# Kernel tuning notes

Hardware: AMD Instinct MI355X
Metric: run time of the kernel (lower is better)

Reference implementation:

```python
"""Hybrid chunk-causal streaming-encoder trunk (YOCO-style dual path).

Layers 0..N_A_LAYERS-1: pre-RMSNorm S5 diagonal state-space mixer (64 groups of 16
channels, each driving a 64-dim complex-diagonal MIMO state, ZOH discretised,
associative scan over positions, Re(C s) + D u, GELU, GLU), then a SwiGLU FFN.
After the last S5 layer (including its FFN) one shared K/V is computed: RMSNorm,
then a single projection to [K1 | K2 | V] with partial rotary on K1/K2.
Layers N_A_LAYERS..DEPTH-1: pre-RMSNorm differential attention (own queries Q1/Q2,
learned lambda, per-head RMSNorm, (1 - lambda_init) scale, output projection)
reading the shared K/V under the block-causal chunk mask, then a SwiGLU FFN.
Final RMSNorm.

Input  x: (BATCH, SEQ, D_MODEL) float32.  Output: (BATCH, SEQ, D_MODEL).
"""
import math
import jax, jax.numpy as jnp
from jax import lax

D_MODEL = 1024
BATCH = 1
SEQ = 16384
DEPTH = 2

CHUNK = 64
N_A_LAYERS = DEPTH // 2
N_B_LAYERS = DEPTH - N_A_LAYERS
SSM_GROUP = 16
N_GROUPS = D_MODEL // SSM_GROUP
SSM_STATE = 64
DT_MIN = 1e-3
DT_MAX = 1e-1
N_HEADS = 8
HEAD_DIM = 64
V_DIM = 2 * HEAD_DIM
ROT_DIM = HEAD_DIM // 4
ROPE_THETA = 500000.0
Q_BLOCK = 128
LAMBDA_INIT_STD = 0.1
FFN_HIDDEN = ((8 * D_MODEL + 3 * 256 - 1) // (3 * 256)) * 256
EPS = 1e-6


def rmsnorm(x, g):
    xf = x.astype(jnp.float32)
    xf = xf * lax.rsqrt(jnp.mean(xf * xf, axis=-1, keepdims=True) + EPS)
    return (xf * g.astype(jnp.float32)).astype(x.dtype)


def apply_partial_rope(x, pos):
    half = ROT_DIM // 2
    inv_freq = ROPE_THETA ** (-jnp.arange(half, dtype=jnp.float32) * 2.0 / ROT_DIM)
    ang = pos.astype(jnp.float32)[:, None] * inv_freq[None, :]
    cos = jnp.cos(ang)[None, :, None, :]
    sin = jnp.sin(ang)[None, :, None, :]
    xf = x.astype(jnp.float32)
    x1 = xf[..., :half]
    x2 = xf[..., half:ROT_DIM]
    rest = xf[..., ROT_DIM:]
    return jnp.concatenate([x1 * cos - x2 * sin, x2 * cos + x1 * sin, rest], axis=-1)


def swiglu(hn, w1, w3, w2):
    return (jax.nn.silu(hn @ w1) * (hn @ w3)) @ w2


def _cdiag_combine(e1, e2):
    a1r, a1i, b1r, b1i = e1
    a2r, a2i, b2r, b2i = e2
    return (a2r * a1r - a2i * a1i,
            a2r * a1i + a2i * a1r,
            a2r * b1r - a2i * b1i + b2r,
            a2r * b1i + a2i * b1r + b2i)


def s5_mixer(u, lam_re, lam_im, log_dt, b_re, b_im, c_re, c_im, d_skip, w_glu):
    f32 = jnp.float32
    bsz, L, _ = u.shape
    uf = u.astype(f32)
    lr, li = lam_re.astype(f32), lam_im.astype(f32)
    dt = jnp.exp(log_dt.astype(f32))[:, None]
    mag = jnp.exp(lr * dt)
    abar_re, abar_im = mag * jnp.cos(li * dt), mag * jnp.sin(li * dt)
    nr, ni = abar_re - 1.0, abar_im
    den = lr * lr + li * li
    fr = (nr * lr + ni * li) / den
    fi = (ni * lr - nr * li) / den
    br, bi = b_re.astype(f32), b_im.astype(f32)
    bb_re = fr[..., None] * br - fi[..., None] * bi
    bb_im = fr[..., None] * bi + fi[..., None] * br
    ug = uf.reshape(bsz, L, N_GROUPS, SSM_GROUP)
    bu_re = jnp.einsum('blgc,gpc->blgp', ug, bb_re)
    bu_im = jnp.einsum('blgc,gpc->blgp', ug, bb_im)
    a_re = jnp.broadcast_to(abar_re, bu_re.shape)
    a_im = jnp.broadcast_to(abar_im, bu_im.shape)
    _, _, s_re, s_im = lax.associative_scan(_cdiag_combine, (a_re, a_im, bu_re, bu_im), axis=1)
    y = (jnp.einsum('blgp,gcp->blgc', s_re, c_re.astype(f32))
         - jnp.einsum('blgp,gcp->blgc', s_im, c_im.astype(f32)))
    y = y.reshape(bsz, L, D_MODEL) + d_skip.astype(f32) * uf
    z = jax.nn.gelu(y)
    za, zb = jnp.split(z @ w_glu.astype(f32), 2, axis=-1)
    return (za * jax.nn.sigmoid(zb)).astype(u.dtype)


def shared_kv(h, kv_norm_g, w_kv, pos):
    bsz, L, _ = h.shape
    kv = rmsnorm(h, kv_norm_g) @ w_kv
    hk = N_HEADS * HEAD_DIM
    k1 = kv[..., :hk].reshape(bsz, L, N_HEADS, HEAD_DIM)
    k2 = kv[..., hk:2 * hk].reshape(bsz, L, N_HEADS, HEAD_DIM)
    v = kv[..., 2 * hk:].reshape(bsz, L, N_HEADS, V_DIM).astype(jnp.float32)
    return apply_partial_rope(k1, pos), apply_partial_rope(k2, pos), v


def diff_attention(hn, k1, k2, v, w_q, lq1, lk1, lq2, lk2, subln_g, w_o, lam_init, pos):
    f32 = jnp.float32
    bsz, L, _ = hn.shape
    hq = N_HEADS * HEAD_DIM
    q = hn @ w_q
    q1 = apply_partial_rope(q[..., :hq].reshape(bsz, L, N_HEADS, HEAD_DIM), pos)
    q2 = apply_partial_rope(q[..., hq:].reshape(bsz, L, N_HEADS, HEAD_DIM), pos)
    lam = (jnp.exp(jnp.sum(lq1.astype(f32) * lk1.astype(f32)))
           - jnp.exp(jnp.sum(lq2.astype(f32) * lk2.astype(f32))) + lam_init)
    nblk = L // Q_BLOCK
    q1b = q1.reshape(bsz, nblk, Q_BLOCK, N_HEADS, HEAD_DIM).transpose(1, 0, 2, 3, 4)
    q2b = q2.reshape(bsz, nblk, Q_BLOCK, N_HEADS, HEAD_DIM).transpose(1, 0, 2, 3, 4)
    qpos = pos.reshape(nblk, Q_BLOCK)
    k_chunk = pos // CHUNK
    scale = HEAD_DIM ** -0.5

    def block(args):
        q1c, q2c, qp = args
        mask = (k_chunk[None, :] <= (qp // CHUNK)[:, None])[None, None]
        s1 = jnp.einsum('bqhd,bkhd->bhqk', q1c, k1) * scale
        s2 = jnp.einsum('bqhd,bkhd->bhqk', q2c, k2) * scale
        p1 = jax.nn.softmax(jnp.where(mask, s1, -jnp.inf), axis=-1)
        p2 = jax.nn.softmax(jnp.where(mask, s2, -jnp.inf), axis=-1)
        return jnp.einsum('bhqk,bkhe->bqhe', p1 - lam * p2, v)

    o = lax.map(block, (q1b, q2b, qpos))
    o = o.transpose(1, 0, 2, 3, 4).reshape(bsz, L, N_HEADS, V_DIM)
    o = rmsnorm(o, subln_g) * (1.0 - lam_init)
    return o.reshape(bsz, L, N_HEADS * V_DIM).astype(hn.dtype) @ w_o


def setup_inputs(seed: int = 0) -> dict:
    key = jax.random.key(seed)
    ks = jax.random.split(key, 32)
    f32 = jnp.float32
    D, F, G, P, C = D_MODEL, FFN_HIDDEN, N_GROUPS, SSM_STATE, SSM_GROUP
    nrm = lambda k, shape, s: jax.random.normal(k, shape, f32) * s
    x = jax.random.normal(ks[0], (BATCH, SEQ, D), f32)
    norm_mix_g = 1.0 + nrm(ks[1], (DEPTH, D), 0.02)
    norm_ffn_g = 1.0 + nrm(ks[2], (DEPTH, D), 0.02)
    ffn_w1 = nrm(ks[3], (DEPTH, D, F), D ** -0.5)
    ffn_w3 = nrm(ks[4], (DEPTH, D, F), D ** -0.5)
    ffn_w2 = nrm(ks[5], (DEPTH, F, D), F ** -0.5)
    ssm_lam_re = -0.5 + nrm(ks[6], (N_A_LAYERS, G, P), 0.01)
    ssm_lam_im = math.pi * jnp.arange(P, dtype=f32)[None, None, :] + nrm(ks[7], (N_A_LAYERS, G, P), 0.01)
    ssm_log_dt = jax.random.uniform(ks[8], (N_A_LAYERS, G), f32, math.log(DT_MIN), math.log(DT_MAX))
    ssm_b_re = nrm(ks[9], (N_A_LAYERS, G, P, C), (0.5 / C) ** 0.5)
    ssm_b_im = nrm(ks[10], (N_A_LAYERS, G, P, C), (0.5 / C) ** 0.5)
    ssm_c_re = nrm(ks[11], (N_A_LAYERS, G, C, P), (0.5 / P) ** 0.5)
    ssm_c_im = nrm(ks[12], (N_A_LAYERS, G, C, P), (0.5 / P) ** 0.5)
    ssm_d = nrm(ks[13], (N_A_LAYERS, D), 1.0)
    ssm_w_glu = nrm(ks[14], (N_A_LAYERS, D, 2 * D), D ** -0.5)
    kv_norm_g = 1.0 + nrm(ks[15], (D,), 0.02)
    w_kv = nrm(ks[16], (D, 2 * N_HEADS * HEAD_DIM + N_HEADS * V_DIM), D ** -0.5)
    attn_w_q = nrm(ks[17], (N_B_LAYERS, D, 2 * N_HEADS * HEAD_DIM), D ** -0.5)
    attn_lq1 = nrm(ks[18], (N_B_LAYERS, HEAD_DIM), LAMBDA_INIT_STD)
    attn_lk1 = nrm(ks[19], (N_B_LAYERS, HEAD_DIM), LAMBDA_INIT_STD)
    attn_lq2 = nrm(ks[20], (N_B_LAYERS, HEAD_DIM), LAMBDA_INIT_STD)
    attn_lk2 = nrm(ks[21], (N_B_LAYERS, HEAD_DIM), LAMBDA_INIT_STD)
    attn_subln_g = 1.0 + nrm(ks[22], (N_B_LAYERS, V_DIM), 0.02)
    attn_w_o = nrm(ks[23], (N_B_LAYERS, N_HEADS * V_DIM, D), (N_HEADS * V_DIM) ** -0.5)
    final_norm_g = 1.0 + nrm(ks[24], (D,), 0.02)
    return {"x": x, "norm_mix_g": norm_mix_g, "norm_ffn_g": norm_ffn_g,
            "ffn_w1": ffn_w1, "ffn_w3": ffn_w3, "ffn_w2": ffn_w2,
            "ssm_lam_re": ssm_lam_re, "ssm_lam_im": ssm_lam_im, "ssm_log_dt": ssm_log_dt,
            "ssm_b_re": ssm_b_re, "ssm_b_im": ssm_b_im, "ssm_c_re": ssm_c_re, "ssm_c_im": ssm_c_im,
            "ssm_d": ssm_d, "ssm_w_glu": ssm_w_glu, "kv_norm_g": kv_norm_g, "w_kv": w_kv,
            "attn_w_q": attn_w_q, "attn_lq1": attn_lq1, "attn_lk1": attn_lk1,
            "attn_lq2": attn_lq2, "attn_lk2": attn_lk2, "attn_subln_g": attn_subln_g,
            "attn_w_o": attn_w_o, "final_norm_g": final_norm_g}


def reference(x, norm_mix_g, norm_ffn_g, ffn_w1, ffn_w3, ffn_w2,
              ssm_lam_re, ssm_lam_im, ssm_log_dt, ssm_b_re, ssm_b_im, ssm_c_re, ssm_c_im,
              ssm_d, ssm_w_glu, kv_norm_g, w_kv,
              attn_w_q, attn_lq1, attn_lk1, attn_lq2, attn_lk2, attn_subln_g, attn_w_o,
              final_norm_g):
    L = x.shape[1]
    pos = jnp.arange(L, dtype=jnp.int32)
    h = x
    k1 = k2 = v = None
    for l in range(DEPTH):
        hn = rmsnorm(h, norm_mix_g[l])
        if l < N_A_LAYERS:
            h = h + s5_mixer(hn, ssm_lam_re[l], ssm_lam_im[l], ssm_log_dt[l],
                             ssm_b_re[l], ssm_b_im[l], ssm_c_re[l], ssm_c_im[l],
                             ssm_d[l], ssm_w_glu[l])
        else:
            if l == N_A_LAYERS:
                k1, k2, v = shared_kv(h, kv_norm_g, w_kv, pos)
            j = l - N_A_LAYERS
            lam_init = 0.8 - 0.6 * math.exp(-0.3 * l)
            h = h + diff_attention(hn, k1, k2, v, attn_w_q[j], attn_lq1[j], attn_lk1[j],
                                   attn_lq2[j], attn_lk2[j], attn_subln_g[j], attn_w_o[j],
                                   lam_init, pos)
        h = h + swiglu(rmsnorm(h, norm_ffn_g[l]), ffn_w1[l], ffn_w3[l], ffn_w2[l])
    return rmsnorm(h, final_norm_g)
```

## Files before the change

kernel.hip:

```cpp
#include <hip/hip_runtime.h>
#include <hip/hip_cooperative_groups.h>
#include <stdint.h>
#include <string.h>
#include <stdio.h>
namespace cg = cooperative_groups;

typedef unsigned short bf16_t;
typedef short bf16x8 __attribute__((ext_vector_type(8)));
typedef float f32x16 __attribute__((ext_vector_type(16)));
typedef float f32x4 __attribute__((ext_vector_type(4)));
typedef float f32x2 __attribute__((ext_vector_type(2)));
typedef unsigned u32x4 __attribute__((ext_vector_type(4)));
typedef unsigned u32x2 __attribute__((ext_vector_type(2)));

#define L_SEQ 16384
#define DM 1024
#define FFN 2816
#define NTHREADS 512
#ifndef REP_ATTN
#define REP_ATTN 1
#endif
#ifndef REP_UP
#define REP_UP 1
#endif
#define LDS_BYTES 131072
#define EPSV 1e-6f
#define LAM_INIT 0.35550906759096927f
#define QSCALE 0.18033688011112042f

static constexpr size_t MiB = 1024ull * 1024ull;
static constexpr size_t OFF_WGLU = 0;
static constexpr size_t OFF_WUP0 = 4 * MiB;
static constexpr size_t OFF_WDN0 = 15 * MiB;
static constexpr size_t OFF_WKVQ = 20 * MiB + MiB / 2;
static constexpr size_t OFF_WO = 26 * MiB + MiB / 2;
static constexpr size_t OFF_WUP1 = 28 * MiB + MiB / 2;
static constexpr size_t OFF_WDN1 = 39 * MiB + MiB / 2;
static constexpr size_t OFF_SSQ = 45 * MiB;
static constexpr size_t OFF_A64 = 49 * MiB;
static constexpr size_t OFF_BAR = 49 * MiB + MiB / 2;
static constexpr size_t OFF_A = 50 * MiB;
static constexpr size_t OFF_HN0 = OFF_A;
static constexpr size_t OFF_Z = OFF_A + 32 * MiB;
static constexpr size_t OFF_ACT = OFF_A;
static constexpr size_t OFF_K1 = OFF_A;
static constexpr size_t OFF_K2 = OFF_A + 16 * MiB;
static constexpr size_t OFF_VT = OFF_A + 32 * MiB;
static constexpr size_t OFF_Q1 = OFF_A + 64 * MiB;
static constexpr size_t OFF_Q2 = OFF_A + 80 * MiB;
static constexpr size_t OFF_B = 146 * MiB;
static constexpr size_t OFF_KT = OFF_B;
static constexpr size_t OFF_W1 = OFF_B + 4 * MiB;
static constexpr size_t OFF_W3 = OFF_B + 20 * MiB;
static constexpr size_t OFF_SLOC = OFF_B + 36 * MiB;
static constexpr size_t OFF_SPREV = OFF_B + 44 * MiB;
static constexpr size_t OFF_HB = OFF_B;
static constexpr size_t OFF_ON = OFF_B + 32 * MiB;
// ... 31 lines not shown
    int tid = get_tid(wave_s);
    const int lane = tid & 63;
    const int wn = wave_s >> 2, wm = wave_s & 3;
    const int lr = lane & 31, h = lane >> 5;
    const int nk0 = nk0_ * 2, nk1 = nk1_ * 2, nk = nk0 + nk1;
    const int cch = (lane & 3) ^ ((lane >> 4) & 3);
    const int row0 = wave_s * 32 + (lane >> 2);
    f32x16 acc[4][2];
#pragma unroll
    for (int a = 0; a < 4; ++a)
#pragma unroll
        for (int b = 0; b < 2; ++b)
#pragma unroll
            for (int r = 0; r < 16; ++r) acc[a][b][r] = 0.f;
    auto issue = [&](int t) {
        const bool first = t < nk0;
        const bf16_t* W = first ? s0.W : s1.W; const bf16_t* X = first ? s0.X : s1.X;
        const long wrs = first ? s0.wrs : s1.wrs, xrs = first ? s0.xrs : s1.xrs;
        const long wkhi = first ? s0.wkhi : s1.wkhi, xkhi = first ? s0.xkhi : s1.xkhi;
        const int kt = first ? t : t - nk0;
        const long kc = kt * 2 + (cch >> 1);
        const bf16_t* wp = W + (long)row0 * wrs + kc * wkhi + (cch & 1) * 8;
        const bf16_t* xp = X + (long)row0 * xrs + kc * xkhi + (cch & 1) * 8;
        char* st = lds + (t & 3) * 32768 + wave_s * 2048;
        __builtin_amdgcn_global_load_lds((const unsigned*)wp, (__attribute__((address_space(3))) unsigned*)(st), 16, 0, 0);
        __builtin_amdgcn_global_load_lds((const unsigned*)(wp + 16 * wrs), (__attribute__((address_space(3))) unsigned*)(st + 1024), 16, 0, 0);
        __builtin_amdgcn_global_load_lds((const unsigned*)xp, (__attribute__((address_space(3))) unsigned*)(st + 16384), 16, 0, 0);
        __builtin_amdgcn_global_load_lds((const unsigned*)(xp + 16 * xrs), (__attribute__((address_space(3))) unsigned*)(st + 16384 + 1024), 16, 0, 0);
    };
    const int sw = (lr >> 2) & 3;
    const int aoff = (wn * 128 + lr) * 64, boff = 16384 + (wm * 64 + lr) * 64;
    const int ch0 = ((0 + h) ^ sw) << 4, ch1 = ((2 + h) ^ sw) << 4;
    bf16x8 a0[4], b0[2], a1[4], b1[2];
    asm volatile("s_waitcnt vmcnt(0)" ::: "memory");
    issue(0); issue(1); issue(2); issue(3);
    asm volatile("s_waitcnt vmcnt(12)" ::: "memory");
    __builtin_amdgcn_s_barrier(); asm volatile("" ::: "memory");
#pragma unroll
    for (int nb = 0; nb < 4; ++nb) a0[nb] = *(const bf16x8*)(lds + aoff + nb * 2048 + ch0);
#pragma unroll
    for (int mb = 0; mb < 2; ++mb) b0[mb] = *(const bf16x8*)(lds + boff + mb * 2048 + ch0);
    for (int t = 0; t < nk; ++t) {
        const char* st = lds + (t & 3) * 32768;
#pragma unroll
        for (int nb = 0; nb < 4; ++nb) a1[nb] = *(const bf16x8*)(st + aoff + nb * 2048 + ch1);
#pragma unroll
        for (int mb = 0; mb < 2; ++mb) b1[mb] = *(const bf16x8*)(st + boff + mb * 2048 + ch1);
#pragma unroll
        for (int nb = 0; nb < 4; ++nb)
#pragma unroll
            for (int mb = 0; mb < 2; ++mb) acc[nb][mb] = __builtin_amdgcn_mfma_f32_32x32x16_bf16(a0[nb], b0[mb], acc[nb][mb], 0, 0, 0);
        const int rem = nk - 1 - t;
        if (rem >= 3) asm volatile("s_waitcnt vmcnt(8)" ::: "memory");
        else if (rem == 2) asm volatile("s_waitcnt vmcnt(4)" ::: "memory");
        else asm volatile("s_waitcnt vmcnt(0)" ::: "memory");
        asm volatile("s_waitcnt lgkmcnt(0)" ::: "memory");
        __builtin_amdgcn_s_barrier(); asm volatile("" ::: "memory");
        if (t + 4 < nk) issue(t + 4);
        if (t + 1 < nk) {
            const char* sn = lds + ((t + 1) & 3) * 32768;
#pragma unroll
            for (int nb = 0; nb < 4; ++nb) a0[nb] = *(const bf16x8*)(sn + aoff + nb * 2048 + ch0);
#pragma unroll
            for (int mb = 0; mb < 2; ++mb) b0[mb] = *(const bf16x8*)(sn + boff + mb * 2048 + ch0);
        }
#pragma unroll
        for (int nb = 0; nb < 4; ++nb)
#pragma unroll
            for (int mb = 0; mb < 2; ++mb) acc[nb][mb] = __builtin_amdgcn_mfma_f32_32x32x16_bf16(a1[nb], b1[mb], acc[nb][mb], 0, 0, 0);
    }
    TileCtx c; c.wn = wn; c.wm = wm; c.lane = lane;
    epi(acc, c);
}

__device__ __forceinline__ float rstd_from(const float* ssq, int npart, int token) {
    float s = 0.f;
    for (int i = 0; i < npart; ++i) s += ssq[(size_t)i * L_SEQ + token];
    return rsqrtf(s * (1.0f / DM) + EPSV);
}

struct EpiSloc {
    float* dst;
    __device__ __forceinline__ void operator()(f32x16 (&acc)[4][2], const TileCtx& c) const {
        if (c.wn != 0) return;
        const int lr = c.lane & 31, h = c.lane >> 5;
#pragma unroll
        for (int mb = 0; mb < 2; ++mb) { const int m = c.wm * 64 + mb * 32 + lr;
#pragma unroll
            for (int nb = 0; nb < 4; ++nb)
#pragma unroll
                for (int rq = 0; rq < 4; ++rq) { const int n = nb * 32 + rq * 8 + 4 * h;
                    f32x4 v = {acc[nb][mb][4 * rq], acc[nb][mb][4 * rq + 1], acc[nb][mb][4 * rq + 2], acc[nb][mb][4 * rq + 3]};
                    *(f32x4*)(dst + (size_t)m * 128 + n) = v; } }
    }
};

struct EpiS5 {
    const bf16_t* hn0; const float* dskip; bf16_t* z; int g; int n0;
    __device__ __forceinline__ void operator()(f32x16 (&acc)[4][2], const TileCtx& c) const {
        const int lr = c.lane & 31, h = c.lane >> 5;
#pragma unroll
        for (int mb = 0; mb < 2; ++mb) { const int j = c.wm * 64 + mb * 32 + lr;
            u32x2 uu[16];
#pragma unroll
            for (int q = 0; q < 16; ++q) { const int n = n0 + c.wn * 128 + (q >> 2) * 32 + (q & 3) * 8 + 4 * h; uu[q] = *(const u32x2*)(hn0 + (size_t)(j * 64 + (n >> 4)) * DM + g * 16 + (n & 15)); }
            asm volatile("" ::: "memory");
#pragma unroll
            for (int q = 0; q < 16; ++q) { const int nb = q >> 2, rq = q & 3; const int n = n0 + c.wn * 128 + nb * 32 + rq * 8 + 4 * h; const int t = n >> 4, cc = n & 15;
                const size_t off = (size_t)(j * 64 + t) * DM + g * 16 + cc; const f32x4 d4 = *(const f32x4*)(dskip + g * 16 + cc);
                const float y0 = acc[nb][mb][4 * rq] + d4[0] * bf_lo(uu[q][0]), y1 = acc[nb][mb][4 * rq + 1] + d4[1] * bf_hi(uu[q][0]);
                const float y2 = acc[nb][mb][4 * rq + 2] + d4[2] * bf_lo(uu[q][1]), y3 = acc[nb][mb][4 * rq + 3] + d4[3] * bf_hi(uu[q][1]);
                u32x2 o; o[0] = pk_bf16(gelu_tanh(y0), gelu_tanh(y1)); o[1] = pk_bf16(gelu_tanh(y2), gelu_tanh(y3));
                *(u32x2*)(z + off) = o; }
            asm volatile("" ::: "memory"); }
    }
};

struct EpiGlu {
    const float* x; float* out; bf16_t* hb; float* ssq; int n0, m0;
    __device__ __forceinline__ void operator()(f32x16 (&acc)[4][2], const TileCtx& c) const {
        const int lr = c.lane & 31, h = c.lane >> 5;
#pragma unroll
        for (int mb = 0; mb < 2; ++mb) { const int m = m0 + c.wm * 64 + mb * 32 + lr; float s = 0.f;
            const size_t rowoff = (size_t)m * DM + ((n0 + c.wn * 128) >> 1) + 4 * h;
            f32x4 xv[8];
#pragma unroll
            for (int q = 0; q < 8; ++q) xv[q] = *(const f32x4*)(x + rowoff + (q >> 1) * 16 + (q & 1) * 8);
            asm volatile("" ::: "memory");
#pragma unroll
            for (int q = 0; q < 8; ++q) { const int nb = q >> 1, rg = q & 1; const size_t off = rowoff + nb * 16 + rg * 8; f32x4 o;
#pragma unroll
                for (int e = 0; e < 4; ++e) { o[e] = xv[q][e] + acc[nb][mb][rg * 8 + e] * sigmoidf_(acc[nb][mb][rg * 8 + 4 + e]); s += o[e] * o[e]; }
                *(f32x4*)(out + off) = o; u32x2 b; b[0] = pk_bf16(o[0], o[1]); b[1] = pk_bf16(o[2], o[3]); *(u32x2*)(hb + off) = b; }
            asm volatile("" ::: "memory");
            s += __shfl_xor(s, 32);
            if (h == 0) ssq[(size_t)((n0 >> 8) * 2 + c.wn) * L_SEQ + m] = s; }
    }
};

struct EpiUp {
    const float* ssq; int npart; bf16_t* act; int n0, m0;
    __device__ __forceinline__ void operator()(f32x16 (&acc)[4][2], const TileCtx& c) const {
        const int lr = c.lane & 31, h = c.lane >> 5;
#pragma unroll
        for (int mb = 0; mb < 2; ++mb) { const int m = m0 + c.wm * 64 + mb * 32 + lr; const float rs = rstd_from(ssq, npart, m);
#pragma unroll
            for (int nb = 0; nb < 4; ++nb)
#pragma unroll
                for (int rg = 0; rg < 2; ++rg) { const int f = ((n0 + c.wn * 128 + nb * 32) >> 1) + rg * 8 + 4 * h; float o[4];
#pragma unroll
                    for (int e = 0; e < 4; ++e) { const float a = acc[nb][mb][rg * 8 + e] * rs, b = acc[nb][mb][rg * 8 + 4 + e] * rs; o[e] = a * sigmoidf_(a) * b; }
                    u32x2 bb; bb[0] = pk_bf16(o[0], o[1]); bb[1] = pk_bf16(o[2], o[3]); *(u32x2*)(act + (size_t)m * FFN + f) = bb; } }
    }
};

struct EpiRes {
    float* out; bf16_t* hb; float* ssq; int n0, m0;
    __device__ __forceinline__ void operator()(f32x16 (&acc)[4][2], const TileCtx& c) const {
        const int lr = c.lane & 31, h = c.lane >> 5;
#pragma unroll
        for (int mb = 0; mb < 2; ++mb) { const int m = m0 + c.wm * 64 + mb * 32 + lr; float s = 0.f;
            const size_t rowoff = (size_t)m * DM + n0 + c.wn * 128 + 4 * h;
#pragma unroll
            for (int np = 0; np < 2; ++np) {
                f32x4 o[8];
#pragma unroll
                for (int q = 0; q < 8; ++q) o[q] = *(const f32x4*)(out + rowoff + (np * 2 + (q >> 2)) * 32 + (q & 3) * 8);
                asm volatile("" ::: "memory");
#pragma unroll
                for (int q = 0; q < 8; ++q) { const int nb = np * 2 + (q >> 2), rq = q & 3; const size_t off = rowoff + nb * 32 + rq * 8;
#pragma unroll
                    for (int e = 0; e < 4; ++e) { o[q][e] += acc[nb][mb][4 * rq + e]; s += o[q][e] * o[q][e]; }
                    *(f32x4*)(out + off) = o[q];
                    if (hb) { u32x2 b; b[0] = pk_bf16(o[q][0], o[q][1]); b[1] = pk_bf16(o[q][2], o[q][3]); *(u32x2*)(hb + off) = b; } }
                asm volatile("" ::: "memory");
            }
            s += __shfl_xor(s, 32);
            if (h == 0) ssq[(size_t)((n0 >> 8) * 2 + c.wn) * L_SEQ + m] = s; }
    }
};

struct EpiKvq {
    const float* ssq; int npart; char* ws; int n0, m0;
    __device__ __forceinline__ void operator()(f32x16 (&acc)[4][2], const TileCtx& c) const {
        const int lr = c.lane & 31, h = c.lane >> 5;
        const bool isV = (n0 >= 1024 && n0 < 2048);
#pragma unroll
        for (int mb = 0; mb < 2; ++mb) { const int m = m0 + c.wm * 64 + mb * 32 + lr; const float rs = rstd_from(ssq, npart, m);
            if (isV) {
                const int mp = (m & ~12) | ((m & 4) << 1) | ((m & 8) >> 1);
                bf16_t* vt = (bf16_t*)(ws + OFF_VT);
#pragma unroll
                for (int nb = 0; nb < 4; ++nb)
#pragma unroll
                    for (int r = 0; r < 16; ++r) { const int nl = n0 - 1024 + c.wn * 128 + nb * 32 + (r & 3) + 8 * (r >> 2) + 4 * h;
                        vt[(size_t)nl * L_SEQ + mp] = (bf16_t)(pk_bf16(acc[nb][mb][r] * rs, 0.f) & 0xffffu); }
            } else {
                size_t base; int nl;
                if (n0 < 512) { base = OFF_K1; nl = n0; } else if (n0 < 1024) { base = OFF_K2; nl = n0 - 512; } else if (n0 < 2560) { base = OFF_Q1; nl = n0 - 2048; } else { base = OFF_Q2; nl = n0 - 2560; }
                bf16_t* dst = (bf16_t*)(ws + base);
                float cs[4], sn[4];
#pragma unroll
                for (int e = 0; e < 4; ++e) { const int i = 4 * h + e;
                    const float invf = (i == 0) ? 1.0f : (i == 1) ? 0.19391188f : (i == 2) ? 0.037601817f : (i == 3) ? 0.0072914392f : (i == 4) ? 0.0014142136f : (i == 5) ? 0.00027423282f : (i == 6) ? 5.3176997e-05f : 1.0311653e-05f;
                    const float ang = (float)m * invf; double rev = (double)ang * 0.15915494309189535; rev -= rint(rev); const float fr = (float)rev;
                    cs[e] = __builtin_amdgcn_cosf(fr); sn[e] = __builtin_amdgcn_sinf(fr); }
#pragma unroll
                for (int nb = 0; nb < 4; ++nb) {
                    const int nn = nl + c.wn * 128 + nb * 32; const int head = nn >> 6, d0 = nn & 63;
                    float v[16];
#pragma unroll
                    for (int r = 0; r < 16; ++r) v[r] = acc[nb][mb][r] * rs;
                    if (d0 == 0) {
#pragma unroll
                        for (int e = 0; e < 4; ++e) { const float x1 = v[e], x2 = v[4 + e]; v[e] = x1 * cs[e] - x2 * sn[e]; v[4 + e] = x2 * cs[e] + x1 * sn[e]; }
                    }
#pragma unroll
                    for (int rq = 0; rq < 4; ++rq) { u32x2 b; b[0] = pk_bf16(v[4 * rq], v[4 * rq + 1]); b[1] = pk_bf16(v[4 * rq + 2], v[4 * rq + 3]);
                        *(u32x2*)(dst + ((size_t)head * L_SEQ + m) * 64 + d0 + rq * 8 + 4 * h) = b; }
                }
            } }
// ... 103 lines not shown
#pragma unroll
        for (int i = 0; i < 4; ++i) { v[i] = *(const f32x4*)(p.x + (size_t)row * DM + lane * 4 + 256 * i); s += v[i][0] * v[i][0] + v[i][1] * v[i][1] + v[i][2] * v[i][2] + v[i][3] * v[i][3]; }
#pragma unroll
        for (int o = 32; o >= 1; o >>= 1) s += __shfl_xor(s, o);
        const float rs = rsqrtf(s * (1.0f / DM) + EPSV);
#pragma unroll
        for (int i = 0; i < 4; ++i) { const f32x4 g = *(const f32x4*)(p.norm_mix_g + lane * 4 + 256 * i);
            u32x2 o; o[0] = pk_bf16(v[i][0] * rs * g[0], v[i][1] * rs * g[1]); o[1] = pk_bf16(v[i][2] * rs * g[2], v[i][3] * rs * g[3]);
            *(u32x2*)(hn0 + (size_t)row * DM + lane * 4 + 256 * i) = o; }
    }
}

__device__ __forceinline__ void attn_item(const int wave_s, const Params& p, int head, int qb, float lam, char* lds) {
    int tid = get_tid(wave_s); asm volatile("" : "+v"(tid));
    const int lane = tid & 63, wid = tid >> 6;
    const int mp = wid >> 2, g = wid & 3;
    const int lr = lane & 31, h = lane >> 5, sw = (lane >> 1) & 7;
    const bf16_t* K1 = (const bf16_t*)(p.ws + OFF_K1) + (size_t)head * L_SEQ * 64;
    const bf16_t* K2 = (const bf16_t*)(p.ws + OFF_K2) + (size_t)head * L_SEQ * 64;
    const bf16_t* VT = (const bf16_t*)(p.ws + OFF_VT) + (size_t)head * 128 * L_SEQ;
    const bf16_t* Q = (const bf16_t*)(p.ws + (mp ? OFF_Q2 : OFF_Q1)) + (size_t)head * L_SEQ * 64;
    const int q0 = qb * 128 + g * 32;
    bf16x8 qf[4];
#pragma unroll
    for (int s = 0; s < 4; ++s) qf[s] = *(const bf16x8*)(Q + (size_t)(q0 + lr) * 64 + 16 * s + 8 * h);
    const int nkt = 2 * qb + 2;
    const int my_last = 2 * qb + (g >> 1);
    f32x16 O[4];
#pragma unroll
    for (int e = 0; e < 4; ++e)
#pragma unroll
        for (int r = 0; r < 16; ++r) O[e][r] = 0.f;
    float m_run = -1e30f, l_run = 0.f;
    const int r0 = tid >> 3, c8 = tid & 7;
    const int kofs = r0 * 128 + ((c8 ^ ((r0 >> 1) & 7)) << 4);
    u32x4 sk1, sk2, sv0, sv1;
    auto gload = [&](int kt) {
        sk1 = *(const u32x4*)(K1 + (size_t)(kt * 64 + r0) * 64 + c8 * 8);
        sk2 = *(const u32x4*)(K2 + (size_t)(kt * 64 + r0) * 64 + c8 * 8);
        sv0 = *(const u32x4*)(VT + (size_t)r0 * L_SEQ + kt * 64 + c8 * 8);
        sv1 = *(const u32x4*)(VT + (size_t)(r0 + 64) * L_SEQ + kt * 64 + c8 * 8);
    };
    auto lstore = [&](int buf) {
        char* b = lds + buf * 32768 + kofs;
        *(u32x4*)(b) = sk1; *(u32x4*)(b + 8192) = sk2; *(u32x4*)(b + 16384) = sv0; *(u32x4*)(b + 16384 + 8192) = sv1;
    };
    gload(0); lstore(0); __syncthreads();
    for (int kt = 0; kt < nkt; ++kt) {
        if (kt + 1 < nkt) gload(kt + 1);
        if (kt <= my_last) {
            const char* kb_ = lds + (kt & 1) * 32768 + mp * 8192 + lr * 128;
            const char* vb_ = lds + (kt & 1) * 32768 + 16384 + lr * 128;
            f32x16 S[2];
#pragma unroll
            for (int kb = 0; kb < 2; ++kb) {
#pragma unroll
                for (int r = 0; r < 16; ++r) S[kb][r] = 0.f;
#pragma unroll
                for (int s = 0; s < 4; ++s) { const bf16x8 kf = *(const bf16x8*)(kb_ + kb * 4096 + (((2 * s + h) ^ sw) << 4));
                    S[kb] = __builtin_amdgcn_mfma_f32_32x32x16_bf16(kf, qf[s], S[kb], 0, 0, 0); }
            }
            float mt = S[0][0];
#pragma unroll
            for (int r = 1; r < 16; ++r) mt = fmaxf(mt, S[0][r]);
#pragma unroll
            for (int r = 0; r < 16; ++r) mt = fmaxf(mt, S[1][r]);
            mt = fmaxf(mt, __shfl_xor(mt, 32));
            const bool need = mt > m_run + 8.0f;
            if (__any(need)) {
                const float mnew = need ? mt : m_run;
                const float alpha = fast_exp2(m_run - mnew);
                m_run = mnew; l_run *= alpha;
#pragma unroll
                for (int e = 0; e < 4; ++e)
#pragma unroll
                    for (int r = 0; r < 16; ++r) O[e][r] *= alpha;
            }
            float ls = 0.f;
            bf16x8 pf[2][2];
#pragma unroll
            for (int kb = 0; kb < 2; ++kb)
#pragma unroll
                for (int s = 0; s < 2; ++s) { float e_[8];
#pragma unroll
                    for (int j = 0; j < 8; ++j) { e_[j] = fast_exp2(S[kb][8 * s + j] - m_run); ls += e_[j]; }
                    u32x4 pk; pk[0] = pk_bf16(e_[0], e_[1]); pk[1] = pk_bf16(e_[2], e_[3]); pk[2] = pk_bf16(e_[4], e_[5]); pk[3] = pk_bf16(e_[6], e_[7]);
                    pf[kb][s] = __builtin_bit_cast(bf16x8, pk); }
            l_run += ls;
#pragma unroll
            for (int kb = 0; kb < 2; ++kb)
#pragma unroll
                for (int s = 0; s < 2; ++s)
#pragma unroll
                    for (int e = 0; e < 4; ++e) { const bf16x8 vf = *(const bf16x8*)(vb_ + e * 4096 + (((4 * kb + 2 * s + h) ^ sw) << 4));
                        O[e] = __builtin_amdgcn_mfma_f32_32x32x16_bf16(vf, pf[kb][s], O[e], 0, 0, 0); }
        }
        if (kt + 1 < nkt) lstore((kt + 1) & 1);
        __syncthreads();
    }
    const float lt = l_run + __shfl_xor(l_run, 32);
    const float inv = fast_rcp(lt) * (mp ? lam : 1.0f);
    float* ex = (float*)lds;
    if (mp == 1) {
#pragma unroll
        for (int e = 0; e < 4; ++e)
#pragma unroll
            for (int r = 0; r < 16; ++r) ex[((g * 4 + e) * 16 + r) * 64 + lane] = O[e][r] * inv;
    }
    __syncthreads();
    if (mp == 0) {
        float ss = 0.f;
#pragma unroll
        for (int e = 0; e < 4; ++e)
#pragma unroll
            for (int r = 0; r < 16; ++r) { const float o = O[e][r] * inv - ex[((g * 4 + e) * 16 + r) * 64 + lane]; O[e][r] = o; ss += o * o; }
        ss += __shfl_xor(ss, 32);
        const float rs = rsqrtf(ss * (1.0f / 128.0f) + EPSV) * (1.0f - LAM_INIT);
        bf16_t* on = (bf16_t*)(p.ws + OFF_ON) + (size_t)(q0 + lr) * DM + head * 128;
#pragma unroll
        for (int e = 0; e < 4; ++e)
#pragma unroll
            for (int rq = 0; rq < 4; ++rq) { const int ee = e * 32 + rq * 8 + 4 * h; const f32x4 gg = *(const f32x4*)(p.subln_g + ee);
                u32x2 b; b[0] = pk_bf16(O[e][4 * rq] * rs * gg[0], O[e][4 * rq + 1] * rs * gg[1]); b[1] = pk_bf16(O[e][4 * rq + 2] * rs * gg[2], O[e][4 * rq + 3] * rs * gg[3]);
                *(u32x2*)(on + ee) = b; }
    }
    __syncthreads();
}


__device__ __forceinline__ void gbar(const int wave_s, unsigned* ctr, unsigned target) {
    __syncthreads();
    if (get_tid(wave_s) == 0) {
// ... 3 lines not shown
        while (__hip_atomic_load(ctr, __ATOMIC_RELAXED, __HIP_MEMORY_SCOPE_AGENT) < target) __builtin_amdgcn_s_sleep(2);
        __builtin_amdgcn_fence(__ATOMIC_ACQUIRE, "agent");
        asm volatile("s_waitcnt vmcnt(0)" ::: "memory");
    }
    __syncthreads();
}


__device__ __forceinline__ bool tile_map(int r, int bid, int nb, int NT, int& nt, int& mt) {
    if (nb == 256) {
        const int x = bid & 7, li = bid >> 3, q = li + 32 * r;
        if (q >= 8 * NT) return false;
        const int mi = q & 3, rest = q >> 2, mg = rest / NT;
        nt = rest - mg * NT; mt = x * 8 + mg * 4 + mi; return true;
    }
    const int t = bid + r * nb; if (t >= NT * 64) return false;
    nt = t % NT; mt = t / NT; return true;
}

__global__ void __launch_bounds__(NTHREADS) mega(const Params p) {
    __shared__ __attribute__((aligned(16))) char lds[LDS_BYTES];
    cg::grid_group grid = cg::this_grid();
    const int wave_s = __builtin_amdgcn_readfirstlane((int)(threadIdx.x >> 6));
    const int nb = gridDim.x, bid = blockIdx.x;
    char* ws = p.ws;
    bf16_t* hn0 = (bf16_t*)(ws + OFF_HN0);
    bf16_t* hb = (bf16_t*)(ws + OFF_HB);
    float* ssq0 = (float*)(ws + OFF_SSQ);
    float* ssq1 = ssq0 + 16 * L_SEQ; float* ssq2 = ssq1 + 16 * L_SEQ; float* ssq3 = ssq2 + 16 * L_SEQ;
    const Seg nul = {nullptr, 0, 0, nullptr, 0, 0};
    unsigned* bar = (unsigned*)(ws + OFF_BAR); unsigned nbar = 0;

    { const int nitems = 64 + p.ntiles_w + 256;
      for (int it = bid; it < nitems; it += nb) {
          if (it < 64) s5_tables(wave_s, p, it, lds);
          else if (it < 64 + p.ntiles_w) wtile(wave_s, p, it - 64, lds);
          else rms0_item(wave_s, p, it - 64 - p.ntiles_w);
      } }
    grid.sync();
    for (int g = bid; g < 64; g += nb) {
        Seg s = {(const bf16_t*)(ws + OFF_W1) + (size_t)g * 128 * 1024, 1024, 16, hn0 + g * 16, 65536, 1024};
        EpiSloc e = {(float*)(ws + OFF_SLOC) + (size_t)g * 256 * 128};
        gemm_tile(wave_s, lds, s, 16, nul, 0, e);
    }
    gbar(wave_s, bar, (unsigned)nb * (++nbar));
    for (int t0 = bid; t0 < 256; t0 += nb) {
        const int t = (nb == 256) ? ((t0 & 7) * 32 + (t0 >> 3)) : t0;
        const int g = t >> 2, i = 3 - (t & 3);
        bf16_t* sprev = (bf16_t*)(ws + OFF_SPREV) + (size_t)t * 256 * 128;
        {
            const int lane_ = get_tid(wave_s) & 63, w_ = wave_s;
            const f32x2 a = ((const f32x2*)(ws + OFF_A64))[g * 64 + lane_];
            const float* sl = (const float*)(ws + OFF_SLOC) + (size_t)g * 256 * 128 + (size_t)(w_ * 32) * 128;
            float xr[32], xi[32];
#pragma unroll
            for (int j = 0; j < 32; ++j) { xr[j] = sl[j * 128 + lane_]; xi[j] = sl[j * 128 + 64 + lane_]; }
            float sr = 0.f, si = 0.f;
#pragma unroll
            for (int j = 0; j < 32; ++j) { const float nr = a[0] * sr - a[1] * si + xr[j], ni = a[0] * si + a[1] * sr + xi[j]; sr = nr; si = ni; }
            f32x2* carry = (f32x2*)lds;
            { f32x2 c; c[0] = sr; c[1] = si; carry[w_ * 64 + lane_] = c; }
            float pr = a[0], pi = a[1];
#pragma unroll
            for (int q = 0; q < 5; ++q) { const float nr = pr * pr - pi * pi, ni = 2.f * pr * pi; pr = nr; pi = ni; }
            __syncthreads();
#pragma unroll
            for (int j = 0; j < 32; ++j) { xr[j] = __builtin_nontemporal_load(sl + j * 128 + lane_); xi[j] = __builtin_nontemporal_load(sl + j * 128 + 64 + lane_); }
            sr = 0.f; si = 0.f;
            for (int v = 0; v < w_; ++v) { const f32x2 c = carry[v * 64 + lane_]; const float nr = pr * sr - pi * si + c[0], ni = pr * si + pi * sr + c[1]; sr = nr; si = ni; }
            bf16_t* sp = sprev + (size_t)(w_ * 32) * 128;
#pragma unroll
            for (int j = 0; j < 32; ++j) {
                sp[j * 128 + lane_] = (bf16_t)(pk_bf16(sr, 0.f) & 0xffffu); sp[j * 128 + 64 + lane_] = (bf16_t)(pk_bf16(si, 0.f) & 0xffffu);
                const float nr = a[0] * sr - a[1] * si + xr[j], ni = a[0] * si + a[1] * sr + xi[j]; sr = nr; si = ni;
            }
            __threadfence();
        }
        __syncthreads();
        Seg s0 = {(const bf16_t*)(ws + OFF_KT) + (size_t)g * 127 * 256 + 63 * 256 + (size_t)(i * 256) * 16, 16, -256, hn0 + g * 16, 65536, 1024};
        Seg s1 = {(const bf16_t*)(ws + OFF_W3) + (size_t)g * 1024 * 128 + (size_t)(i * 256) * 128, 128, 16, sprev, 128, 16};
        EpiS5 e = {hn0, p.ssm_d, (bf16_t*)(ws + OFF_Z), g, i * 256};
        gemm_tile(wave_s, lds, s0, 4 * (i + 1), s1, 2, e);
    }
    gbar(wave_s, bar, (unsigned)nb * (++nbar));
    for (int r = 0, nt, mt; tile_map(r, bid, nb, 8, nt, mt); ++r) {
        Seg s = {(const bf16_t*)(ws + OFF_WGLU) + (size_t)nt * 256 * DM, DM, 16, (const bf16_t*)(ws + OFF_Z) + (size_t)mt * 256 * DM, DM, 16};
        EpiGlu e = {p.x, p.out, hb, ssq0, nt * 256, mt * 256};
        gemm_tile(wave_s, lds, s, 16, nul, 0, e);
    }
    gbar(wave_s, bar, (unsigned)nb * (++nbar));
#pragma unroll
    for (int layer = 0; layer < 2; ++layer) {
        if (layer == 1) {
            for (int r = 0, nt, mt; tile_map(r, bid, nb, 12, nt, mt); ++r) {
                Seg s = {(const bf16_t*)(ws + OFF_WKVQ) + (size_t)nt * 256 * DM, DM, 16, hb + (size_t)mt * 256 * DM, DM, 16};
                EpiKvq e = {ssq1, 8, ws, nt * 256, mt * 256};
                gemm_tile(wave_s, lds, s, 16, nul, 0, e);
            }
            gbar(wave_s, bar, (unsigned)nb * (++nbar));
            {
                float a1 = 0.f, a2 = 0.f;
                for (int i = 0; i < 64; ++i) { a1 += p.lq1[i] * p.lk1[i]; a2 += p.lq2[i] * p.lk2[i]; }
                const float lam = expf(a1) - expf(a2) + LAM_INIT;
                for (int rep = 0; rep < REP_ATTN; ++rep)
                for (int it = bid; it < 1024; it += nb) {
                    const int head = it & 7, r = it >> 3, rnd = r >> 5, j = r & 31;
                    const int qb = (rnd == 0) ? 127 - j : (rnd == 1) ? 64 + j : (rnd == 2) ? 63 - j : j;
                    attn_item(wave_s, p, head, qb, lam, lds);
                }
            }
            gbar(wave_s, bar, (unsigned)nb * (++nbar));
            for (int r = 0, nt, mt; tile_map(r, bid, nb, 4, nt, mt); ++r) {
                Seg s = {(const bf16_t*)(ws + OFF_WO) + (size_t)nt * 256 * DM, DM, 16, (const bf16_t*)(ws + OFF_ON) + (size_t)mt * 256 * DM, DM, 16};
                EpiRes e = {p.out, hb, ssq2, nt * 256, mt * 256};
                gemm_tile(wave_s, lds, s, 16, nul, 0, e);
            }
            gbar(wave_s, bar, (unsigned)nb * (++nbar));
        }
        {
            const bf16_t* wup = (const bf16_t*)(ws + (layer ? OFF_WUP1 : OFF_WUP0));
            const float* sq = layer ? ssq2 : ssq0; const int npart = layer ? 8 : 16;
            for (int rep = 0; rep < REP_UP; ++rep)
            for (int r = 0, nt, mt; tile_map(r, bid, nb, 22, nt, mt); ++r) {
                Seg s = {wup + (size_t)nt * 256 * DM, DM, 16, hb + (size_t)mt * 256 * DM, DM, 16};
                EpiUp e = {sq, npart, (bf16_t*)(ws + OFF_ACT), nt * 256, mt * 256};
                gemm_tile(wave_s, lds, s, 16, nul, 0, e);
            }
        }
        gbar(wave_s, bar, (unsigned)nb * (++nbar));
        {
            const bf16_t* wdn = (const bf16_t*)(ws + (layer ? OFF_WDN1 : OFF_WDN0));
            for (int r = 0, nt, mt; tile_map(r, bid, nb, 4, nt, mt); ++r) {
                Seg s = {wdn + (size_t)nt * 256 * FFN, FFN, 16, (const bf16_t*)(ws + OFF_ACT) + (size_t)mt * 256 * FFN, FFN, 16};
                EpiRes e = {p.out, layer ? (bf16_t*)nullptr : hb, layer ? ssq3 : ssq1, nt * 256, mt * 256};
                gemm_tile(wave_s, lds, s, FFN / 64, nul, 0, e);
            }
        }
        gbar(wave_s, bar, (unsigned)nb * (++nbar));
    }
    {
        const int lane = get_tid(wave_s) & 63, wid = wave_s;
        for (int row = bid * 8 + wid; row < L_SEQ; row += nb * 8) {
            float s = 0.f;
            for (int i = 0; i < 8; ++i) s += ssq3[(size_t)i * L_SEQ + row];
            const float rs = rsqrtf(s * (1.0f / DM) + EPSV);
#pragma unroll
            for (int i = 0; i < 4; ++i) { const size_t off = (size_t)row * DM + lane * 4 + 256 * i;
                f32x4 v = *(const f32x4*)(p.out + off); const f32x4 g = *(const f32x4*)(p.final_g + lane * 4 + 256 * i);
                v[0] *= rs * g[0]; v[1] *= rs * g[1]; v[2] *= rs * g[2]; v[3] *= rs * g[3]; *(f32x4*)(p.out + off) = v; }
        }
    }
}

static void add_job(Params& P, int& nt, const float* src, bf16_t* dst, const float* gain, int K, int N, int ld, int col0, int mode, int rowoff, float scale) {
    WJob& J = P.jobs[P.njobs++];
    J.src = src; J.dst = dst; J.gain = gain; J.K = K; J.N = N; J.ldsrc = ld; J.col0 = col0; J.mode = mode; J.rowoff = rowoff; J.scale = scale; J.tile0 = nt; J.ntn = N / 64; J.pad = 0;
    nt += (K / 64) * (N / 64);
}

// ... 39 lines not shown
```

Before: 2.488 ms.

## Pipeline attention K/V loads via async LDS DMA and prefetch RMS stats before GEMM

```diff
diff --git a/kernel.hip b/kernel.hip
--- a/kernel.hip
+++ b/kernel.hip
@@ -23,6 +23,11 @@
 #ifndef REP_UP
 #define REP_UP 1
 #endif
+#define REP_GLU 1
+#define REP_KVQ 1
+#define REP_S5 1
+#define REP_SLOC 1
+#define REP_PREP 1
 #define LDS_BYTES 131072
 #define EPSV 1e-6f
 #define LAM_INIT 0.35550906759096927f
@@ -120,7 +125,7 @@
     const int aoff = (wn * 128 + lr) * 64, boff = 16384 + (wm * 64 + lr) * 64;
     const int ch0 = ((0 + h) ^ sw) << 4, ch1 = ((2 + h) ^ sw) << 4;
     bf16x8 a0[4], b0[2], a1[4], b1[2];
-    asm volatile("s_waitcnt vmcnt(0)" ::: "memory");
+    epi.pre(wm, lane, wn);
     issue(0); issue(1); issue(2); issue(3);
     asm volatile("s_waitcnt vmcnt(12)" ::: "memory");
     __builtin_amdgcn_s_barrier(); asm volatile("" ::: "memory");
@@ -161,14 +166,20 @@
     epi(acc, c);
 }
 
-__device__ __forceinline__ float rstd_from(const float* ssq, int npart, int token) {
+template <int NPART>
+__device__ __forceinline__ float rstd_from(const float* ssq, int token) {
+    float v[NPART];
+#pragma unroll
+    for (int i = 0; i < NPART; ++i) v[i] = ssq[(size_t)i * L_SEQ + token];
     float s = 0.f;
-    for (int i = 0; i < npart; ++i) s += ssq[(size_t)i * L_SEQ + token];
+#pragma unroll
+    for (int i = 0; i < NPART; ++i) s += v[i];
     return rsqrtf(s * (1.0f / DM) + EPSV);
 }
 
 struct EpiSloc {
     float* dst;
+    __device__ __forceinline__ void pre(int, int, int) {}
     __device__ __forceinline__ void operator()(f32x16 (&acc)[4][2], const TileCtx& c) const {
         if (c.wn != 0) return;
         const int lr = c.lane & 31, h = c.lane >> 5;
@@ -185,6 +196,7 @@
 
 struct EpiS5 {
     const bf16_t* hn0; const float* dskip; bf16_t* z; int g; int n0;
+    __device__ __forceinline__ void pre(int, int, int) {}
     __device__ __forceinline__ void operator()(f32x16 (&acc)[4][2], const TileCtx& c) const {
         const int lr = c.lane & 31, h = c.lane >> 5;
 #pragma unroll
@@ -206,6 +218,7 @@
 
 struct EpiGlu {
     const float* x; float* out; bf16_t* hb; float* ssq; int n0, m0;
+    __device__ __forceinline__ void pre(int, int, int) {}
     __device__ __forceinline__ void operator()(f32x16 (&acc)[4][2], const TileCtx& c) const {
         const int lr = c.lane & 31, h = c.lane >> 5;
 #pragma unroll
@@ -226,12 +239,15 @@
     }
 };
 
-struct EpiUp {
-    const float* ssq; int npart; bf16_t* act; int n0, m0;
+template <int NPART> struct EpiUp {
+    const float* ssq; bf16_t* act; int n0, m0; float rsv[2];
+    __device__ __forceinline__ void pre(int wm, int lane, int) {
+#pragma unroll
+        for (int mb = 0; mb < 2; ++mb) rsv[mb] = rstd_from<NPART>(ssq, m0 + wm * 64 + mb * 32 + (lane & 31)); }
     __device__ __forceinline__ void operator()(f32x16 (&acc)[4][2], const TileCtx& c) const {
         const int lr = c.lane & 31, h = c.lane >> 5;
 #pragma unroll
-        for (int mb = 0; mb < 2; ++mb) { const int m = m0 + c.wm * 64 + mb * 32 + lr; const float rs = rstd_from(ssq, npart, m);
+        for (int mb = 0; mb < 2; ++mb) { const int m = m0 + c.wm * 64 + mb * 32 + lr; const float rs = rsv[mb];
 #pragma unroll
             for (int nb = 0; nb < 4; ++nb)
 #pragma unroll
@@ -244,6 +260,7 @@
 
 struct EpiRes {
     float* out; bf16_t* hb; float* ssq; int n0, m0;
+    __device__ __forceinline__ void pre(int, int, int) {}
     __device__ __forceinline__ void operator()(f32x16 (&acc)[4][2], const TileCtx& c) const {
         const int lr = c.lane & 31, h = c.lane >> 5;
 #pragma unroll
@@ -269,12 +286,15 @@
 };
 
 struct EpiKvq {
-    const float* ssq; int npart; char* ws; int n0, m0;
+    const float* ssq; char* ws; int n0, m0; float rsv[2];
+    __device__ __forceinline__ void pre(int wm, int lane, int) {
+#pragma unroll
+        for (int mb = 0; mb < 2; ++mb) rsv[mb] = rstd_from<8>(ssq, m0 + wm * 64 + mb * 32 + (lane & 31)); }
     __device__ __forceinline__ void operator()(f32x16 (&acc)[4][2], const TileCtx& c) const {
         const int lr = c.lane & 31, h = c.lane >> 5;
         const bool isV = (n0 >= 1024 && n0 < 2048);
 #pragma unroll
-        for (int mb = 0; mb < 2; ++mb) { const int m = m0 + c.wm * 64 + mb * 32 + lr; const float rs = rstd_from(ssq, npart, m);
+        for (int mb = 0; mb < 2; ++mb) { const int m = m0 + c.wm * 64 + mb * 32 + lr; const float rs = rsv[mb];
             if (isV) {
                 const int mp = (m & ~12) | ((m & 4) << 1) | ((m & 8) >> 1);
                 bf16_t* vt = (bf16_t*)(ws + OFF_VT);
@@ -444,34 +464,48 @@
 #pragma unroll
         for (int r = 0; r < 16; ++r) O[e][r] = 0.f;
     float m_run = -1e30f, l_run = 0.f;
-    const int r0 = tid >> 3, c8 = tid & 7;
-    const int kofs = r0 * 128 + ((c8 ^ ((r0 >> 1) & 7)) << 4);
-    u32x4 sk1, sk2, sv0, sv1;
-    auto gload = [&](int kt) {
-        sk1 = *(const u32x4*)(K1 + (size_t)(kt * 64 + r0) * 64 + c8 * 8);
-        sk2 = *(const u32x4*)(K2 + (size_t)(kt * 64 + r0) * 64 + c8 * 8);
-        sv0 = *(const u32x4*)(VT + (size_t)r0 * L_SEQ + kt * 64 + c8 * 8);
-        sv1 = *(const u32x4*)(VT + (size_t)(r0 + 64) * L_SEQ + kt * 64 + c8 * 8);
+    const int lrow = lane >> 3;
+    const int ck = (lane & 7) ^ (((wave_s & 1) * 4 + (lane >> 4)) & 7);
+    const int cv0 = (lane & 7) ^ (lane >> 4), cv1 = (lane & 7) ^ (4 + (lane >> 4));
+    const bf16_t* k1p = K1 + (size_t)(wave_s * 8 + lrow) * 64 + ck * 8;
+    const bf16_t* k2p = K2 + (size_t)(wave_s * 8 + lrow) * 64 + ck * 8;
+    const bf16_t* v0p = VT + (size_t)(wave_s * 16 + lrow) * L_SEQ + cv0 * 8;
+    const bf16_t* v1p = VT + (size_t)(wave_s * 16 + 8 + lrow) * L_SEQ + cv1 * 8;
+    auto issue = [&](int kt) {
+        char* st = lds + (kt & 3) * 32768;
+        __builtin_amdgcn_global_load_lds((const unsigned*)(k1p + (size_t)kt * 4096), (__attribute__((address_space(3))) unsigned*)(st + wave_s * 1024), 16, 0, 0);
+        __builtin_amdgcn_global_load_lds((const unsigned*)(k2p + (size_t)kt * 4096), (__attribute__((address_space(3))) unsigned*)(st + 8192 + wave_s * 1024), 16, 0, 0);
+        __builtin_amdgcn_global_load_lds((const unsigned*)(v0p + kt * 64), (__attribute__((address_space(3))) unsigned*)(st + 16384 + wave_s * 2048), 16, 0, 0);
+        __builtin_amdgcn_global_load_lds((const unsigned*)(v1p + kt * 64), (__attribute__((address_space(3))) unsigned*)(st + 16384 + wave_s * 2048 + 1024), 16, 0, 0);
     };
-    auto lstore = [&](int buf) {
-        char* b = lds + buf * 32768 + kofs;
-        *(u32x4*)(b) = sk1; *(u32x4*)(b + 8192) = sk2; *(u32x4*)(b + 16384) = sv0; *(u32x4*)(b + 16384 + 8192) = sv1;
-    };
-    gload(0); lstore(0); __syncthreads();
+    issue(0); issue(1);
+    if (nkt > 2) issue(2);
+    if (nkt > 2) asm volatile("s_waitcnt vmcnt(8)" ::: "memory");
+    else asm volatile("s_waitcnt vmcnt(4)" ::: "memory");
+    __builtin_amdgcn_s_barrier(); asm volatile("" ::: "memory");
+    const int koff_ = mp * 8192 + lr * 128, voff_ = 16384 + lr * 128;
+    int chk[4], chv[4];
+#pragma unroll
+    for (int s = 0; s < 4; ++s) { chk[s] = ((2 * s + h) ^ sw) << 4; chv[s] = chk[s]; }
+    bf16x8 kf[8], vf[8];
+#pragma unroll
+    for (int i = 0; i < 8; ++i) kf[i] = *(const bf16x8*)(lds + koff_ + (i >> 2) * 4096 + chk[i & 3]);
     for (int kt = 0; kt < nkt; ++kt) {
-        if (kt + 1 < nkt) gload(kt + 1);
-        if (kt <= my_last) {
-            const char* kb_ = lds + (kt & 1) * 32768 + mp * 8192 + lr * 128;
-            const char* vb_ = lds + (kt & 1) * 32768 + 16384 + lr * 128;
-            f32x16 S[2];
+        const bool active = kt <= my_last;
+        const char* stg = lds + (kt & 3) * 32768;
+        f32x16 S[2];
+        bf16x8 pf[2][2];
+        if (active) {
 #pragma unroll
             for (int kb = 0; kb < 2; ++kb) {
 #pragma unroll
                 for (int r = 0; r < 16; ++r) S[kb][r] = 0.f;
 #pragma unroll
-                for (int s = 0; s < 4; ++s) { const bf16x8 kf = *(const bf16x8*)(kb_ + kb * 4096 + (((2 * s + h) ^ sw) << 4));
-                    S[kb] = __builtin_amdgcn_mfma_f32_32x32x16_bf16(kf, qf[s], S[kb], 0, 0, 0); }
-            }
+                for (int s = 0; s < 4; ++s) S[kb] = __builtin_amdgcn_mfma_f32_32x32x16_bf16(kf[kb * 4 + s], qf[s], S[kb], 0, 0, 0);
+            }
+#pragma unroll
+            for (int i = 0; i < 8; ++i) vf[i] = *(const bf16x8*)(stg + voff_ + (i & 3) * 4096 + chv[i >> 2]);
+            __builtin_amdgcn_sched_barrier(0);
             float mt = S[0][0];
 #pragma unroll
             for (int r = 1; r < 16; ++r) mt = fmaxf(mt, S[0][r]);
@@ -489,7 +523,6 @@
                     for (int r = 0; r < 16; ++r) O[e][r] *= alpha;
             }
             float ls = 0.f;
-            bf16x8 pf[2][2];
 #pragma unroll
             for (int kb = 0; kb < 2; ++kb)
 #pragma unroll
@@ -499,17 +532,28 @@
                     u32x4 pk; pk[0] = pk_bf16(e_[0], e_[1]); pk[1] = pk_bf16(e_[2], e_[3]); pk[2] = pk_bf16(e_[4], e_[5]); pk[3] = pk_bf16(e_[6], e_[7]);
                     pf[kb][s] = __builtin_bit_cast(bf16x8, pk); }
             l_run += ls;
-#pragma unroll
-            for (int kb = 0; kb < 2; ++kb)
-#pragma unroll
-                for (int s = 0; s < 2; ++s)
-#pragma unroll
-                    for (int e = 0; e < 4; ++e) { const bf16x8 vf = *(const bf16x8*)(vb_ + e * 4096 + (((4 * kb + 2 * s + h) ^ sw) << 4));
-                        O[e] = __builtin_amdgcn_mfma_f32_32x32x16_bf16(vf, pf[kb][s], O[e], 0, 0, 0); }
-        }
-        if (kt + 1 < nkt) lstore((kt + 1) & 1);
-        __syncthreads();
-    }
+        }
+        const int rem = nkt - 1 - kt;
+        if (rem >= 2) asm volatile("s_waitcnt vmcnt(4)" ::: "memory");
+        else asm volatile("s_waitcnt vmcnt(0)" ::: "memory");
+        __builtin_amdgcn_s_barrier(); asm volatile("" ::: "memory");
+        if (kt + 3 < nkt) issue(kt + 3);
+        if (kt + 1 <= my_last) {
+            const char* sn = lds + ((kt + 1) & 3) * 32768;
+#pragma unroll
+            for (int i = 0; i < 8; ++i) kf[i] = *(const bf16x8*)(sn + koff_ + (i >> 2) * 4096 + chk[i & 3]);
+        }
+        __builtin_amdgcn_sched_barrier(0);
+        if (active) {
+#pragma unroll
+            for (int i = 0; i < 8; ++i) O[i & 3] = __builtin_amdgcn_mfma_f32_32x32x16_bf16(vf[i], pf[0][i >> 2], O[i & 3], 0, 0, 0);
+#pragma unroll
+            for (int i = 0; i < 8; ++i) vf[i] = *(const bf16x8*)(stg + voff_ + (i & 3) * 4096 + (((4 + 2 * (i >> 2) + h) ^ sw) << 4));
+#pragma unroll
+            for (int i = 0; i < 8; ++i) O[i & 3] = __builtin_amdgcn_mfma_f32_32x32x16_bf16(vf[i], pf[1][i >> 2], O[i & 3], 0, 0, 0);
+        }
+    }
+    __syncthreads();
     const float lt = l_run + __shfl_xor(l_run, 32);
     const float inv = fast_rcp(lt) * (mp ? lam : 1.0f);
     float* ex = (float*)lds;
@@ -579,18 +623,21 @@
     unsigned* bar = (unsigned*)(ws + OFF_BAR); unsigned nbar = 0;
 
     { const int nitems = 64 + p.ntiles_w + 256;
+      for (int rep = 0; rep < REP_PREP; ++rep)
       for (int it = bid; it < nitems; it += nb) {
           if (it < 64) s5_tables(wave_s, p, it, lds);
           else if (it < 64 + p.ntiles_w) wtile(wave_s, p, it - 64, lds);
           else rms0_item(wave_s, p, it - 64 - p.ntiles_w);
       } }
     grid.sync();
+    for (int rep = 0; rep < REP_SLOC; ++rep)
     for (int g = bid; g < 64; g += nb) {
         Seg s = {(const bf16_t*)(ws + OFF_W1) + (size_t)g * 128 * 1024, 1024, 16, hn0 + g * 16, 65536, 1024};
         EpiSloc e = {(float*)(ws + OFF_SLOC) + (size_t)g * 256 * 128};
         gemm_tile(wave_s, lds, s, 16, nul, 0, e);
     }
     gbar(wave_s, bar, (unsigned)nb * (++nbar));
+    for (int rep = 0; rep < REP_S5; ++rep)
     for (int t0 = bid; t0 < 256; t0 += nb) {
         const int t = (nb == 256) ? ((t0 & 7) * 32 + (t0 >> 3)) : t0;
         const int g = t >> 2, i = 3 - (t & 3);
@@ -630,6 +677,7 @@
         gemm_tile(wave_s, lds, s0, 4 * (i + 1), s1, 2, e);
     }
     gbar(wave_s, bar, (unsigned)nb * (++nbar));
+    for (int rep = 0; rep < REP_GLU; ++rep)
     for (int r = 0, nt, mt; tile_map(r, bid, nb, 8, nt, mt); ++r) {
         Seg s = {(const bf16_t*)(ws + OFF_WGLU) + (size_t)nt * 256 * DM, DM, 16, (const bf16_t*)(ws + OFF_Z) + (size_t)mt * 256 * DM, DM, 16};
         EpiGlu e = {p.x, p.out, hb, ssq0, nt * 256, mt * 256};
@@ -639,9 +687,10 @@
 #pragma unroll
     for (int layer = 0; layer < 2; ++layer) {
         if (layer == 1) {
+            for (int rep = 0; rep < REP_KVQ; ++rep)
             for (int r = 0, nt, mt; tile_map(r, bid, nb, 12, nt, mt); ++r) {
                 Seg s = {(const bf16_t*)(ws + OFF_WKVQ) + (size_t)nt * 256 * DM, DM, 16, hb + (size_t)mt * 256 * DM, DM, 16};
-                EpiKvq e = {ssq1, 8, ws, nt * 256, mt * 256};
+                EpiKvq e = {ssq1, ws, nt * 256, mt * 256, {0.f, 0.f}};
                 gemm_tile(wave_s, lds, s, 16, nul, 0, e);
             }
             gbar(wave_s, bar, (unsigned)nb * (++nbar));
@@ -666,12 +715,11 @@
         }
         {
             const bf16_t* wup = (const bf16_t*)(ws + (layer ? OFF_WUP1 : OFF_WUP0));
-            const float* sq = layer ? ssq2 : ssq0; const int npart = layer ? 8 : 16;
             for (int rep = 0; rep < REP_UP; ++rep)
             for (int r = 0, nt, mt; tile_map(r, bid, nb, 22, nt, mt); ++r) {
                 Seg s = {wup + (size_t)nt * 256 * DM, DM, 16, hb + (size_t)mt * 256 * DM, DM, 16};
-                EpiUp e = {sq, npart, (bf16_t*)(ws + OFF_ACT), nt * 256, mt * 256};
-                gemm_tile(wave_s, lds, s, 16, nul, 0, e);
+                if (layer == 0) { EpiUp<16> e = {ssq0, (bf16_t*)(ws + OFF_ACT), nt * 256, mt * 256, {0.f, 0.f}}; gemm_tile(wave_s, lds, s, 16, nul, 0, e); }
+                else { EpiUp<8> e = {ssq2, (bf16_t*)(ws + OFF_ACT), nt * 256, mt * 256, {0.f, 0.f}}; gemm_tile(wave_s, lds, s, 16, nul, 0, e); }
             }
         }
         gbar(wave_s, bar, (unsigned)nb * (++nbar));
```

Result: no change. 2.453 ms (-1.4%).
